# Kernel optimization log

Hardware: AMD Instinct MI355X
Metric: run time of the kernel (lower is better)

Reference implementation:

```python
import math
import jax
import jax.numpy as jnp
from jax import lax

D_MODEL = 1024
BATCH = 8
SEQ = 2048
DEPTH = 1
DEC_BATCH = 128
DEC_SEQ = 1

D_LRU = D_MODEL
LRU_BLOCKS = 16
LRU_BLOCK_W = D_LRU // LRU_BLOCKS
LRU_C = 8.0
SSD_EXPAND = 2
D_SSD = SSD_EXPAND * D_MODEL
SSD_HEAD_DIM = 64
SSD_HEADS = D_SSD // SSD_HEAD_DIM
SSD_GROUPS = 4
SSD_HPG = SSD_HEADS // SSD_GROUPS
SSD_STATE = 128
SSD_CHUNK = 128
SSD_CONV_DIM = D_SSD + 2 * SSD_GROUPS * SSD_STATE
CONV_W = 4
N_IN = 2 * D_LRU + D_SSD + SSD_CONV_DIM + SSD_HEADS + 2 * D_MODEL
LN_EPS = 1e-5
RMS_EPS = 1e-5
DEEPNORM_ALPHA = (2.0 * DEPTH) ** 0.25
DEEPNORM_BETA = (8.0 * DEPTH) ** -0.25


def _layer_norm(x, g, b):
    xf = x.astype(jnp.float32)
    mu = jnp.mean(xf, -1, keepdims=True)
    var = jnp.mean(jnp.square(xf - mu), -1, keepdims=True)
    return ((xf - mu) * lax.rsqrt(var + LN_EPS) * g + b).astype(x.dtype)


def _causal_conv(u, buf, w, b):
    T = u.shape[1]
    up = jnp.concatenate([buf.astype(u.dtype), u], axis=1)
    out = b + w[0] * up[:, 0:T]
    for k in range(1, CONV_W):
        out = out + w[k] * up[:, k:k + T]
    return out, up[:, -(CONV_W - 1):]


def _linear_scan(a, b, h0):
    b = b.at[:, 0].add(a[:, 0] * h0)
    def comb(l, r):
        return (l[0] * r[0], r[0] * l[1] + r[1])
    _, h = lax.associative_scan(comb, (a, b), axis=1)
    return h


def _rg_lru(u, h0, wa, ba, wx, bx, lam, seq_start):
    Bn, T, _ = u.shape
    uf = u.astype(jnp.float32)
    ub = uf.reshape(Bn, T, LRU_BLOCKS, LRU_BLOCK_W)
    r = jax.nn.sigmoid(jnp.einsum('btnk,nkj->btnj', ub, wa).reshape(Bn, T, D_LRU) + ba)
    i = jax.nn.sigmoid(jnp.einsum('btnk,nkj->btnj', ub, wx).reshape(Bn, T, D_LRU) + bx)
    log_a = -LRU_C * r * jax.nn.softplus(-lam.astype(jnp.float32))
    a = jnp.exp(log_a)
    mult = jnp.sqrt(-jnp.expm1(2.0 * log_a))
    if seq_start:
        mult = mult.at[:, 0].set(1.0)
    h = _linear_scan(a, mult * i * uf, h0.astype(jnp.float32))
    return h, h[:, -1]


def _ssd(xh, dt, A, Bm, Cm, h0):
    Bn, T = xh.shape[0], xh.shape[1]
    L = min(SSD_CHUNK, T)
    nc = -(-T // L)
    pad = nc * L - T
    if pad:
        pw = lambda t: jnp.pad(t, [(0, 0), (0, pad)] + [(0, 0)] * (t.ndim - 2))
        xh, dt, Bm, Cm = pw(xh), pw(dt), pw(Bm), pw(Cm)
    xs = (xh.astype(jnp.float32) * dt[..., None]).reshape(Bn, nc, L, SSD_GROUPS, SSD_HPG, SSD_HEAD_DIM)
    a = (dt * A).reshape(Bn, nc, L, SSD_GROUPS, SSD_HPG)
    acs = jnp.transpose(jnp.cumsum(a, axis=2), (0, 1, 3, 4, 2))
    Bc = Bm.astype(jnp.float32).reshape(Bn, nc, L, SSD_GROUPS, SSD_STATE)
    Cc = Cm.astype(jnp.float32).reshape(Bn, nc, L, SSD_GROUPS, SSD_STATE)
    mask = jnp.tril(jnp.ones((L, L), dtype=bool))
    seg = acs[..., :, None] - acs[..., None, :]
    decay = jnp.exp(jnp.where(mask, seg, -jnp.inf))
    cb = jnp.einsum('bclgn,bcsgn->bcgls', Cc, Bc)
    y_diag = jnp.einsum('bcgls,bcghls,bcsghp->bclghp', cb, decay, xs)
    decay_end = jnp.exp(acs[..., -1:] - acs)
    states = jnp.einsum('bclgn,bcghl,bclghp->bcghpn', Bc, decay_end, xs)
    chunk_decay = jnp.exp(acs[..., -1])
    h0g = h0.astype(jnp.float32).reshape(Bn, SSD_GROUPS, SSD_HPG, SSD_HEAD_DIM, SSD_STATE)
    def step(h, inp):
        dec, s = inp
        return dec[..., None, None] * h + s, h
    h_last, h_in = lax.scan(step, h0g, (jnp.moveaxis(chunk_decay, 1, 0), jnp.moveaxis(states, 1, 0)))
    h_in = jnp.moveaxis(h_in, 0, 1)
    y_off = jnp.einsum('bclgn,bcghpn,bcghl->bclghp', Cc, h_in, jnp.exp(acs))
    y = (y_diag + y_off).reshape(Bn, nc * L, SSD_HEADS, SSD_HEAD_DIM)[:, :T]
    return y, h_last.reshape(Bn, SSD_HEADS, SSD_HEAD_DIM, SSD_STATE)


def _gated_rmsnorm(y, z, w):
    g = y.astype(jnp.float32) * jax.nn.silu(z.astype(jnp.float32))
    sh = g.shape
    gg = g.reshape(sh[:-1] + (SSD_GROUPS, D_SSD // SSD_GROUPS))
    gg = gg * lax.rsqrt(jnp.mean(gg * gg, -1, keepdims=True) + RMS_EPS)
    return gg.reshape(sh) * w


def _layer(x, c, lru_h0, lru_buf, ssd_h0, ssd_buf, seq_start,
           w_cond, b_cond, w_in, lru_conv_w, lru_conv_b, lru_wa, lru_ba, lru_wx, lru_bx, lru_lambda,
           ssd_conv_w, ssd_conv_b, ssd_dt_bias, ssd_a_log, ssd_d, ssd_norm_w,
           w_lru_proj, w_ssd_proj, w_out, ln_g, ln_b):
    Bn, T, _ = x.shape
    mod = c @ w_cond + b_cond
    shift, scale, gate = mod[:, :D_MODEL], mod[:, D_MODEL:2 * D_MODEL], mod[:, 2 * D_MODEL:]
    h = x * (1.0 + scale[:, None]) + shift[:, None]
    proj = h @ w_in
    o = 0
    lru_x = proj[..., o:o + D_LRU]; o += D_LRU
    lru_z = proj[..., o:o + D_LRU]; o += D_LRU
    ssd_z = proj[..., o:o + D_SSD]; o += D_SSD
    ssd_xbc = proj[..., o:o + SSD_CONV_DIM]; o += SSD_CONV_DIM
    ssd_dt = proj[..., o:o + SSD_HEADS]; o += SSD_HEADS
    merge_logits = proj[..., o:o + 2 * D_MODEL]
    u, lru_buf_new = _causal_conv(lru_x, lru_buf, lru_conv_w, lru_conv_b)
    hs, lru_h_new = _rg_lru(u, lru_h0, lru_wa, lru_ba, lru_wx, lru_bx, lru_lambda, seq_start)
    y_lru = hs * jax.nn.silu(lru_z.astype(jnp.float32))
    xbc, ssd_buf_new = _causal_conv(ssd_xbc, ssd_buf, ssd_conv_w, ssd_conv_b)
    xbc = jax.nn.silu(xbc)
    xs = xbc[..., :D_SSD].reshape(Bn, T, SSD_HEADS, SSD_HEAD_DIM)
    Bm = xbc[..., D_SSD:D_SSD + SSD_GROUPS * SSD_STATE].reshape(Bn, T, SSD_GROUPS, SSD_STATE)
    Cm = xbc[..., D_SSD + SSD_GROUPS * SSD_STATE:].reshape(Bn, T, SSD_GROUPS, SSD_STATE)
    dt = jax.nn.softplus((ssd_dt + ssd_dt_bias).astype(jnp.float32))
    A = -jnp.exp(ssd_a_log.astype(jnp.float32))
    y, ssd_h_new = _ssd(xs, dt, A, Bm, Cm, ssd_h0)
    y = y + ssd_d[:, None] * xs
    y_ssd = _gated_rmsnorm(y.reshape(Bn, T, D_SSD), ssd_z, ssd_norm_w)
    g = jax.nn.sigmoid(merge_logits.astype(jnp.float32))
    merged = g[..., :D_MODEL] * (y_lru @ w_lru_proj) + g[..., D_MODEL:] * (y_ssd @ w_ssd_proj)
    out = merged @ w_out
    x_new = _layer_norm(DEEPNORM_ALPHA * x + gate[:, None] * out, ln_g, ln_b).astype(x.dtype)
    return x_new, lru_h_new, lru_buf_new, ssd_h_new, ssd_buf_new


def setup_inputs(seed: int = 0) -> dict:
    key = jax.random.key(seed)
    ks = jax.random.split(key, 32)
    f32 = jnp.float32
    nrm = lambda k, shape, s: (jax.random.normal(k, shape, f32) * s)
    Dp = DEPTH
    a_c = jax.random.uniform(ks[20], (Dp, D_LRU), f32, 0.9, 0.999)
    s_l = a_c ** (1.0 / LRU_C)
    lru_lambda = jnp.log(s_l) - jnp.log1p(-s_l)
    dt0 = jnp.exp(jax.random.uniform(ks[21], (Dp, SSD_HEADS), f32, math.log(1e-3), math.log(1e-1)))
    ssd_dt_bias = dt0 + jnp.log(-jnp.expm1(-dt0))
    return {
        "x_prompt": nrm(ks[0], (BATCH, SEQ, D_MODEL), 1.0),
        "x_sample": nrm(ks[1], (DEC_BATCH, DEC_SEQ, D_MODEL), 1.0),
        "state_lru_h": nrm(ks[2], (Dp, DEC_BATCH, D_LRU), 0.5),
        "state_lru_conv": nrm(ks[3], (Dp, DEC_BATCH, CONV_W - 1, D_LRU), 1.0),
        "state_ssd_h": nrm(ks[4], (Dp, DEC_BATCH, SSD_HEADS, SSD_HEAD_DIM, SSD_STATE), 0.1),
        "state_ssd_conv": nrm(ks[5], (Dp, DEC_BATCH, CONV_W - 1, SSD_CONV_DIM), 1.0),
        "c_prompt": nrm(ks[6], (BATCH, D_MODEL), 1.0),
        "c_sample": nrm(ks[7], (DEC_BATCH, D_MODEL), 1.0),
        "w_cond": nrm(ks[8], (Dp, D_MODEL, 3 * D_MODEL), 0.2 * D_MODEL ** -0.5),
        "b_cond": nrm(ks[9], (Dp, 3 * D_MODEL), 0.02),
        "w_in": nrm(ks[10], (Dp, D_MODEL, N_IN), D_MODEL ** -0.5),
        "lru_conv_w": nrm(ks[11], (Dp, CONV_W, D_LRU), CONV_W ** -0.5),
        "lru_conv_b": nrm(ks[12], (Dp, D_LRU), 0.02),
        "lru_wa": nrm(ks[13], (Dp, LRU_BLOCKS, LRU_BLOCK_W, LRU_BLOCK_W), LRU_BLOCK_W ** -0.5),
        "lru_ba": nrm(ks[14], (Dp, D_LRU), 0.02),
        "lru_wx": nrm(ks[15], (Dp, LRU_BLOCKS, LRU_BLOCK_W, LRU_BLOCK_W), LRU_BLOCK_W ** -0.5),
        "lru_bx": nrm(ks[16], (Dp, D_LRU), 0.02),
        "lru_lambda": lru_lambda,
        "ssd_conv_w": nrm(ks[17], (Dp, CONV_W, SSD_CONV_DIM), CONV_W ** -0.5),
        "ssd_conv_b": nrm(ks[18], (Dp, SSD_CONV_DIM), 0.02),
        "ssd_dt_bias": ssd_dt_bias,
        "ssd_a_log": jnp.log(jax.random.uniform(ks[22], (Dp, SSD_HEADS), f32, 1.0, 16.0)),
        "ssd_d": 1.0 + nrm(ks[23], (Dp, SSD_HEADS), 0.1),
        "ssd_norm_w": 1.0 + nrm(ks[24], (Dp, D_SSD), 0.1),
        "w_lru_proj": nrm(ks[25], (Dp, D_LRU, D_MODEL), DEEPNORM_BETA * D_LRU ** -0.5),
        "w_ssd_proj": nrm(ks[26], (Dp, D_SSD, D_MODEL), DEEPNORM_BETA * D_SSD ** -0.5),
        "w_out": nrm(ks[27], (Dp, D_MODEL, D_MODEL), DEEPNORM_BETA * D_MODEL ** -0.5),
        "ln_g": 1.0 + nrm(ks[28], (Dp, D_MODEL), 0.1),
        "ln_b": nrm(ks[29], (Dp, D_MODEL), 0.02),
    }


def reference(x_prompt, x_sample, state_lru_h, state_lru_conv, state_ssd_h, state_ssd_conv,
              c_prompt, c_sample, w_cond, b_cond, w_in, lru_conv_w, lru_conv_b, lru_wa, lru_ba,
              lru_wx, lru_bx, lru_lambda, ssd_conv_w, ssd_conv_b, ssd_dt_bias, ssd_a_log, ssd_d,
              ssd_norm_w, w_lru_proj, w_ssd_proj, w_out, ln_g, ln_b):
    xp, xs = x_prompt, x_sample
    Bp = x_prompt.shape[0]
    dt_ = x_prompt.dtype
    p_lh, p_lc, p_sh, p_sc = [], [], [], []
    s_lh, s_lc, s_sh, s_sc = [], [], [], []
    for l in range(DEPTH):
        weights = (w_cond[l], b_cond[l], w_in[l], lru_conv_w[l], lru_conv_b[l], lru_wa[l], lru_ba[l],
                   lru_wx[l], lru_bx[l], lru_lambda[l], ssd_conv_w[l], ssd_conv_b[l], ssd_dt_bias[l],
                   ssd_a_log[l], ssd_d[l], ssd_norm_w[l], w_lru_proj[l], w_ssd_proj[l], w_out[l],
                   ln_g[l], ln_b[l])
        xp, a1, a2, a3, a4 = _layer(
            xp, c_prompt,
            jnp.zeros((Bp, D_LRU), jnp.float32),
            jnp.zeros((Bp, CONV_W - 1, D_LRU), dt_),
            jnp.zeros((Bp, SSD_HEADS, SSD_HEAD_DIM, SSD_STATE), jnp.float32),
            jnp.zeros((Bp, CONV_W - 1, SSD_CONV_DIM), dt_),
            True, *weights)
        p_lh.append(a1); p_lc.append(a2); p_sh.append(a3); p_sc.append(a4)
        xs, b1, b2, b3, b4 = _layer(
            xs, c_sample, state_lru_h[l], state_lru_conv[l], state_ssd_h[l], state_ssd_conv[l],
            False, *weights)
# ... rest of the reference not shown
```

## Files before the change

kernel.hip:

```cpp
#include <hip/hip_runtime.h>
#include <cstdio>
#include <cstdint>
namespace pg8 {
#define PG8_LAS __attribute__((address_space(3)))
typedef unsigned short bf16_t;
typedef short bf16x8 __attribute__((ext_vector_type(8)));
typedef float f32x4 __attribute__((ext_vector_type(4)));
typedef unsigned u32x4 __attribute__((ext_vector_type(4)));
constexpr int BM = 256, BK = 64, HALF = 128, HTB = HALF * BK * 2  , STAGE_BYTES = 8 * HTB, NXCD = 8, WGM = 8;

__host__ __device__ __forceinline__ int lds_byte(int r, int c) { const int st = (r >> 4) * 2 + (c >> 5), rr = r & 15, cc = c & 31, ob = rr * 64 + cc * 2; return st * 1024 + (ob ^ (((ob >> 9) & 1) << 5)); }
__host__ __device__ __forceinline__ void stage_rc(int b, int& R, int& C) { const int st = b / 1024, sb = b % 1024, swz = sb ^ (((sb >> 9) & 1) << 5); R = (st >> 1) * 16 + swz / 64; C = (st & 1) * 32 + (swz % 64) / 2; }
__host__ __device__ __forceinline__ int perm32(int rho) { const int n = rho >> 4, i = rho & 15; return 8 * (i >> 2) + 4 * n + (i & 3); }

struct Unit { int pm, pn; };
struct Gemm { const bf16_t* A; const bf16_t* Bt; int M, N, K; };

struct StaticOrder {
    int nM, nN, nwg, G, c;
    __host__ __device__ void init(int M, int N, int G_, int c_) { nM = M / BM; nN = N / BM; nwg = nM * nN; G = G_; c = c_; }
    __host__ __device__ bool next(int i, Unit& u) const {
        const long L = (long)i * G + c; if (L >= nwg) return false;
        int wgid = (int)L; { const int q = nwg / NXCD, r = nwg % NXCD, xcd = wgid % NXCD, off = wgid / NXCD; wgid = (xcd < r ? xcd * (q + 1) : r * (q + 1) + (xcd - r) * q) + off; }
        const int nig = WGM * nN, gid = wgid / nig, fm = gid * WGM, gsz = (nM - fm) < WGM ? (nM - fm) : WGM;
// ... 477 lines not shown
            s1 += __shfl(s0, 63);
            acs_last = __shfl(s1, 63);
            tab[lane] = s0; tab[64 + lane] = s1; tab[128 + lane] = dt0; tab[192 + lane] = dt1;
            LDS_WAIT(); CFENCE();
        }
        {
            int t_ = threadIdx.x; LAUNDER(t_);
            const int mat = t_ >> 8, tg = (t_ & 255) >> 4, oc = t_ & 15;
            const int chBC = 2048 + mat * 512 + g * 128 + 8 * oc;
            const unsigned voBC = (unsigned)((8 * tg) * NPAD + C_XBC + chBC) * 2u;
            u32x4 rawBC[11];
#pragma unroll
            for (int i = 0; i < 11; ++i) { const int tok = 8 * tg - 3 + i;
                if (c == 0 && tok < 0) rawBC[i] = (u32x4){0u, 0u, 0u, 0u};
                else rawBC[i] = ldg<u32x4>(PROJ, (R0 + i - 3) * (size_t)(NPAD * 2), voBC); }
            LAS unsigned char* rowp = lds + (mat ? O_CC : O_BC) + (8 * tg) * RS + 16 * oc;
            LAS unsigned char* colp = lds + O_BCT + (8 * oc) * RS + 16 * tg;
            LAS float* tabp = tab + 8 * tg;
#pragma unroll
            for (int hc = 0; hc < 2; ++hc) {
                f32x4 w[4], bv;
#pragma unroll
                for (int k = 0; k < 4; ++k) w[k] = ldg<f32x4>(cw, (size_t)(k * 3072 + 4 * hc) * 4, (unsigned)chBC * 4u);
                bv = ldg<f32x4>(cb, (size_t)(4 * hc) * 4, (unsigned)chBC * 4u);
                float oprev[4]; unsigned colpk[4][4];
#pragma unroll
                for (int j = 0; j < 8; ++j) {
                    float o[4];
#pragma unroll
                    for (int e = 0; e < 4; ++e) {
                        const int ee = 4 * hc + e;
                        float v = bv[e] + w[0][e] * bfx(rawBC[j], ee) + w[1][e] * bfx(rawBC[j + 1], ee) + w[2][e] * bfx(rawBC[j + 2], ee) + w[3][e] * bfx(rawBC[j + 3], ee);
                        o[e] = silu(v); }
                    u32x2 rp; rp.x = pk2(o[0], o[1]); rp.y = pk2(o[2], o[3]);
                    *(LAS u32x2*)(rowp + j * RS + 8 * hc) = rp;
                    if (mat == 0) {
                        const float de = fexp(acs_last - tabp[j]);
#pragma unroll
                        for (int e = 0; e < 4; ++e) { const float sv = o[e] * de; if (j & 1) colpk[e][j >> 1] = pk2(oprev[e], sv); else oprev[e] = sv; }
                    }
                }
                if (mat == 0) {
#pragma unroll
                    for (int e = 0; e < 4; ++e) { u32x4 cp; cp.x = colpk[e][0]; cp.y = colpk[e][1]; cp.z = colpk[e][2]; cp.w = colpk[e][3];
                        *(LAS u32x4*)(colp + (4 * hc + e) * RS) = cp; }
                }
                CFENCE();
            }
        }
        {
            int t_ = threadIdx.x; LAUNDER(t_);
            const int tg4 = t_ >> 4, qc = t_ & 15;
            const int chX = h * 64 + 4 * qc;
            const unsigned voX = (unsigned)((4 * tg4) * NPAD + C_XBC + chX) * 2u;
            u32x2 rawX[7];
#pragma unroll
            for (int i = 0; i < 7; ++i) { const int tok = 4 * tg4 - 3 + i;
                if (c == 0 && tok < 0) rawX[i] = (u32x2){0u, 0u};
                else rawX[i] = ldg<u32x2>(PROJ, (R0 + i - 3) * (size_t)(NPAD * 2), voX); }
            f32x4 w[4], bv;
#pragma unroll
            for (int k = 0; k < 4; ++k) w[k] = ldg<f32x4>(cw, (size_t)(k * 3072) * 4, (unsigned)chX * 4u);
            bv = ldg<f32x4>(cb, 0, (unsigned)chX * 4u);
            const f32x4 dt4 = *(const LAS f32x4*)(tab + 128 + 4 * tg4);
            float o[4][4];
#pragma unroll
            for (int j = 0; j < 4; ++j)
#pragma unroll
                for (int e = 0; e < 4; ++e) {
                    float v = bv[e] + w[0][e] * bfx2(rawX[j], e) + w[1][e] * bfx2(rawX[j + 1], e) + w[2][e] * bfx2(rawX[j + 2], e) + w[3][e] * bfx2(rawX[j + 3], e);
                    o[j][e] = silu(v) * dt4[j]; }
            LAS unsigned char* xp = lds + O_XST + (4 * qc) * RS + 8 * tg4;
#pragma unroll
            for (int e = 0; e < 4; ++e) { u32x2 cp; cp.x = pk2(o[0][e], o[1][e]); cp.y = pk2(o[2][e], o[3][e]);
                *(LAS u32x2*)(xp + e * RS) = cp; }
        }
        __syncthreads();
        f32x4 yacc[4], cbv[8];
        {
            int t_ = threadIdx.x; LAUNDER(t_); const int lane = t_ & 63, fr = lane & 15, fq = lane >> 4;
            const LAS unsigned char* fb = lds + fr * RS + 16 * fq;
            bf16x8 cf[4];
#pragma unroll
            for (int k = 0; k < 4; ++k) cf[k] = *(const LAS bf16x8*)(fb + O_CC + l0 * RS + 64 * k);
#pragma unroll
            for (int i = 0; i < 4; ++i) yacc[i] = (f32x4){0.f, 0.f, 0.f, 0.f};
            if (c > 0) {
#pragma unroll
                for (int pt = 0; pt < 4; ++pt)
#pragma unroll
                    for (int k = 0; k < 4; ++k) yacc[pt] = __builtin_amdgcn_mfma_f32_16x16x32_bf16(*(const LAS bf16x8*)(fb + O_HB + 16 * pt * RS + 64 * k), cf[k], yacc[pt], 0, 0, 0);
                const float ea = fexp(tab[l0 + fr]);
#pragma unroll
                for (int pt = 0; pt < 4; ++pt) yacc[pt] *= ea;
            }
#pragma unroll
            for (int st = 0; st < 8; ++st) { cbv[st] = (f32x4){0.f, 0.f, 0.f, 0.f};
#pragma unroll
                for (int k = 0; k < 4; ++k) cbv[st] = __builtin_amdgcn_mfma_f32_16x16x32_bf16(*(const LAS bf16x8*)(fb + O_BC + 16 * st * RS + 64 * k), cf[k], cbv[st], 0, 0, 0); }
            const float dec = fexp(acs_last);
#pragma unroll
            for (int pt = 0; pt < 4; ++pt) sacc[pt] *= dec;
#pragma unroll
            for (int k = 0; k < 4; ++k) { const bf16x8 bt = *(const LAS bf16x8*)(fb + O_BCT + l0 * RS + 64 * k);
#pragma unroll
                for (int pt = 0; pt < 4; ++pt) sacc[pt] = __builtin_amdgcn_mfma_f32_16x16x32_bf16(bt, *(const LAS bf16x8*)(fb + O_XST + 16 * pt * RS + 64 * k), sacc[pt], 0, 0, 0); }
        }
        __syncthreads();
        {
            int t_ = threadIdx.x; LAUNDER(t_); const int lane = t_ & 63, fr = lane & 15, fq = lane >> 4;
            const int l = l0 + fr; const float acs_l = tab[l], dl = D_h * frcp(tab[128 + l]);
            LAS unsigned char* mrow = lds + O_BC + l * RS + 8 * fq;
#pragma unroll
            for (int st = 0; st < 8; ++st) { const f32x4 as = *(const LAS f32x4*)(tab + 16 * st + 4 * fq);
                float m[4];
#pragma unroll
                for (int r = 0; r < 4; ++r) { const int sidx = 16 * st + 4 * fq + r; float v = cbv[st][r] * fexp(acs_l - as[r]); v = (sidx <= l) ? v : 0.f; m[r] = (sidx == l) ? v + dl : v; }
                u32x2 mp; mp.x = pk2(m[0], m[1]); mp.y = pk2(m[2], m[3]);
                *(LAS u32x2*)(mrow + 32 * st) = mp; }
            LDS_WAIT(); CFENCE();
            const LAS unsigned char* fb = lds + fr * RS + 16 * fq;
            const int kmax = wid >> 1;
            for (int k = 0; k <= kmax; ++k) { const bf16x8 mf = *(const LAS bf16x8*)(fb + O_BC + l0 * RS + 64 * k);
#pragma unroll
                for (int pt = 0; pt < 4; ++pt) yacc[pt] = __builtin_amdgcn_mfma_f32_16x16x32_bf16(*(const LAS bf16x8*)(fb + O_XST + 16 * pt * RS + 64 * k), mf, yacc[pt], 0, 0, 0); }
            const unsigned voZ = (unsigned)(fr * NPAD + C_SZ + h * 64 + 4 * fq) * 2u;
            const unsigned voY = (unsigned)(fr * 2048 + h * 64 + 4 * fq) * 2u, voS = (unsigned)(fr * 32 + h) * 4u;
            float ss = 0.f;
#pragma unroll
            for (int pt = 0; pt < 4; ++pt) {
                const u32x2 zr = ldg<u32x2>(PROJ, (R0 + l0) * (size_t)(NPAD * 2) + 32 * pt, voZ);
                const float g0 = yacc[pt][0] * silu(bflo(zr[0])), g1 = yacc[pt][1] * silu(bfhi(zr[0])), g2 = yacc[pt][2] * silu(bflo(zr[1])), g3 = yacc[pt][3] * silu(bfhi(zr[1]));
                ss += (g0 * g0 + g1 * g1) + (g2 * g2 + g3 * g3);
                u32x2 o; o.x = pk2(g0, g1); o.y = pk2(g2, g3);
                stg<u32x2>(YSSD, (R0 + l0) * (size_t)(2048 * 2) + 32 * pt, voY, o); }
            ss += __shfl_xor(ss, 16); ss += __shfl_xor(ss, 32);
            if (fq == 0) stg<float>(SSQ, (R0 + l0) * 128, voS, ss);
        }
        __syncthreads();
        if (c < 15) {
            int t_ = threadIdx.x; LAUNDER(t_); const int lane = t_ & 63, fr = lane & 15, fq = lane >> 4;
            LAS unsigned char* hp = lds + O_HB + fr * RS + (l0 + 4 * fq) * 2;
#pragma unroll
            for (int pt = 0; pt < 4; ++pt) { u32x2 o; o.x = pk2(sacc[pt][0], sacc[pt][1]); o.y = pk2(sacc[pt][2], sacc[pt][3]);
                *(LAS u32x2*)(hp + 16 * pt * RS) = o; }
        }
    }
    {
        const int lane = threadIdx.x & 63, fr = lane & 15, fq = lane >> 4;
        float* so = a.out + O_SHP + ((size_t)(b * NHEAD + h) * 64) * 128;
#pragma unroll
        for (int pt = 0; pt < 4; ++pt) *(f32x4*)(so + (size_t)(16 * pt + fr) * 128 + l0 + 4 * fq) = sacc[pt];
    }
    __syncthreads();
}

__device__ __forceinline__ void lru_prompt_item(const Args& a, LAS unsigned char* lds, int b, int nb, int half) {
    const int tid = threadIdx.x, lane = tid & 63, wid = __builtin_amdgcn_readfirstlane(tid >> 6), fr = lane & 15, fq = lane >> 4;
    constexpr int US = 144;
    LAS unsigned char* ub = lds;
    LAS unsigned char* gwl = lds + 18432;
    LAS unsigned char* uf = lds + 27648;
    LAS float* tot = (LAS float*)(lds + 46080);
    const bf16_t* PROJ = (const bf16_t*)(a.ws + WS_PROJ); bf16_t* YLRU = (bf16_t*)(a.ws + WS_YLRU);
    const bf16_t* GWT = (const bf16_t*)(a.ws + WS_GWT) + (size_t)nb * 8192;
    { const int r = tid >> 3, ck = tid & 7; const int srow = r < 32 ? half * 32 + r : 64 + half * 32 + (r - 32);
        *(LAS u32x4*)(gwl + r * US + 16 * ck) = *(const u32x4*)(GWT + (size_t)srow * 64 + 8 * ck); }
    const int tg = tid >> 4, qc = tid & 15;
    const int chq = nb * 64 + 4 * qc;
    f32x4 cwv[4], cbv;
#pragma unroll
    for (int k = 0; k < 4; ++k) cwv[k] = *(const f32x4*)(a.in[I_LCW] + k * 1024 + chq);
    cbv = *(const f32x4*)(a.in[I_LCB] + chq);
    float ba[2], bx[2], cl[2], carry[2];
#pragma unroll
    for (int ci = 0; ci < 2; ++ci) { const int ch = nb * 64 + half * 32 + 16 * ci + fr; ba[ci] = a.in[I_LBA][ch]; bx[ci] = a.in[I_LBX][ch]; cl[ci] = -8.0f * softplus_acc(-a.in[I_LAM][ch]); carry[ci] = 0.f; }
    const int t0w = 16 * wid;
    for (int c = 0; c < 16; ++c) {
        const size_t R0 = (size_t)b * TSEQ + 128 * c;
        u32x2 raw[7];
#pragma unroll
        for (int i = 0; i < 7; ++i) { const int tok = 4 * tg - 3 + i;
            if (c == 0 && tok < 0) raw[i] = (u32x2){0u, 0u};
            else raw[i] = *(const u32x2*)(PROJ + (R0 + tok) * NPAD + C_LX + chq); }
        bf16_t zr[2][4];
#pragma unroll
        for (int ci = 0; ci < 2; ++ci)
#pragma unroll
            for (int r = 0; r < 4; ++r) zr[ci][r] = PROJ[(R0 + t0w + 4 * fq + r) * NPAD + C_LZ + nb * 64 + half * 32 + 16 * ci + fr];
        {
            float o[4][4];
#pragma unroll
            for (int j = 0; j < 4; ++j)
#pragma unroll
                for (int e = 0; e < 4; ++e) o[j][e] = cbv[e] + cwv[0][e] * bfx2(raw[j], e) + cwv[1][e] * bfx2(raw[j + 1], e) + cwv[2][e] * bfx2(raw[j + 2], e) + cwv[3][e] * bfx2(raw[j + 3], e);
#pragma unroll
            for (int j = 0; j < 4; ++j) { u32x2 p; p.x = pk2(o[j][0], o[j][1]); p.y = pk2(o[j][2], o[j][3]);
                *(LAS u32x2*)(ub + (4 * tg + j) * US + 8 * qc) = p;
                if ((qc >> 3) == half) *(LAS f32x4*)(uf + (4 * tg + j) * US + 16 * (qc & 7)) = (f32x4){o[j][0], o[j][1], o[j][2], o[j][3]}; }
        }
        __syncthreads();
        f32x4 ga[4];
#pragma unroll
        for (int jt = 0; jt < 4; ++jt) { ga[jt] = (f32x4){0.f, 0.f, 0.f, 0.f};
#pragma unroll
            for (int k = 0; k < 2; ++k) ga[jt] = __builtin_amdgcn_mfma_f32_16x16x32_bf16(ldfrag(ub, US, t0w, 32 * k, fr, fq), ldfrag(gwl, US, 16 * jt, 32 * k, fr, fq), ga[jt], 0, 0, 0); }
        float Ar[2][4], Br[2][4];
#pragma unroll
        for (int ci = 0; ci < 2; ++ci) {
            float Aacc = 1.f, Bacc = 0.f;
#pragma unroll
            for (int r = 0; r < 4; ++r) {
                const float u = *(const LAS float*)(uf + (t0w + 4 * fq + r) * US + 4 * (16 * ci + fr));
                const float rg = sigm(ga[ci][r] + ba[ci]), ig = sigm(ga[2 + ci][r] + bx[ci]);
                const float la = cl[ci] * rg, av = fexp(la);
                float mult = sqrtf(neg_expm1(2.0f * la));
                if (c == 0 && wid == 0 && fq == 0 && r == 0) mult = 1.0f;
                const float bb = mult * ig * u;
                Bacc = av * Bacc + bb; Aacc = av * Aacc; Ar[ci][r] = Aacc; Br[ci][r] = Bacc; }
        }
        float Ap[2], Bp[2];
#pragma unroll
        for (int ci = 0; ci < 2; ++ci) { Ap[ci] = 1.f; Bp[ci] = 0.f;
#pragma unroll
            for (int k = 0; k < 3; ++k) { const float Ak = __shfl(Ar[ci][3], 16 * k + fr), Bk = __shfl(Br[ci][3], 16 * k + fr); if (k < fq) { Bp[ci] = Ak * Bp[ci] + Bk; Ap[ci] = Ak * Ap[ci]; } }
            if (fq == 3) { LAS float* tp = tot + (((c & 1) * 8 + wid) * 32 + 16 * ci + fr) * 2; tp[0] = Ar[ci][3] * Ap[ci]; tp[1] = Ar[ci][3] * Bp[ci] + Br[ci][3]; } }
        __syncthreads();
#pragma unroll
        for (int ci = 0; ci < 2; ++ci) {
            float hin = carry[ci], hw = 0.f;
#pragma unroll
            for (int w = 0; w < 8; ++w) { const LAS float* tp = tot + (((c & 1) * 8 + w) * 32 + 16 * ci + fr) * 2; if (w == wid) hw = hin; hin = tp[0] * hin + tp[1]; }
            carry[ci] = hin;
            const float hs = Ap[ci] * hw + Bp[ci];
            const int ch = half * 32 + 16 * ci + fr;
#pragma unroll
            for (int r = 0; r < 4; ++r) { const float hv = Ar[ci][r] * hs + Br[ci][r];
                const float y = hv * silu(bf1(zr[ci][r]));
                YLRU[(R0 + t0w + 4 * fq + r) * 1024 + nb * 64 + ch] = (bf16_t)(pk2(y, 0.f) & 0xffffu); }
        }
    }
    if (wid == 0 && fq == 0) {
#pragma unroll
        for (int ci = 0; ci < 2; ++ci) a.out[O_LHP + (size_t)b * 1024 + nb * 64 + half * 32 + 16 * ci + fr] = carry[ci];
    }
    __syncthreads();
}

__device__ __forceinline__ void ssd_sample_item(const Args& a, LAS unsigned char* lds, int b, int h) {
    const int tid = threadIdx.x, lane = tid & 63;
    const int g = h >> 3; const size_t row = (size_t)MP + b;
    LAS float* sv = (LAS float*)lds;
    LAS float* sg = sv + 384;
    const bf16_t* PROJ = (const bf16_t*)(a.ws + WS_PROJ); bf16_t* YSSD = (bf16_t*)(a.ws + WS_YSSD);
    if (tid < 320) {
        const int cch = tid < 64 ? h * 64 + tid : (tid < 192 ? 2048 + g * 128 + (tid - 64) : 2560 + g * 128 + (tid - 192));
        const float* buf = a.in[I_SSC] + (size_t)b * 3 * 3072 + cch; const float* cw = a.in[I_SCW] + cch;
        float v = a.in[I_SCB][cch] + cw[0] * buf[0] + cw[3072] * buf[3072] + cw[2 * 3072] * buf[2 * 3072] + cw[3 * 3072] * bf1(PROJ[row * NPAD + C_XBC + cch]);
        sv[tid] = silu(v);
    } else if (tid < 384) sv[tid] = bf1(PROJ[row * NPAD + C_SZ + h * 64 + (tid - 320)]);
    const float dts = softplus_acc(((const float*)(a.ws + WS_DT))[row * 32 + h] + a.in[I_DTB][h]);
    const float dA = expf(dts * -expf(a.in[I_ALOG][h])), D_h = a.in[I_SD][h];
    __syncthreads();
    const int l32 = tid & 31, prow = tid >> 5, n0 = 4 * l32;
    const float* hin = a.in[I_SSH] + ((size_t)(b * NHEAD + h) * 64) * 128; float* hout = a.out + O_SHS + ((size_t)(b * NHEAD + h) * 64) * 128;
    const f32x4 Bv = *(const LAS f32x4*)(sv + 64 + n0), Cv = *(const LAS f32x4*)(sv + 192 + n0);
    f32x4 h0[4];
#pragma unroll
    for (int ps = 0; ps < 4; ++ps) h0[ps] = *(const f32x4*)(hin + (size_t)(ps * 16 + prow) * 128 + n0);
#pragma unroll
    for (int ps = 0; ps < 4; ++ps) { const int pp = ps * 16 + prow; const float xv = sv[pp], xdt = dts * xv;
        const f32x4 hn = h0[ps] * dA + Bv * xdt;
        *(f32x4*)(hout + (size_t)pp * 128 + n0) = hn;
        float part = (hn[0] * Cv[0] + hn[1] * Cv[1]) + (hn[2] * Cv[2] + hn[3] * Cv[3]);
#pragma unroll
        for (int o = 1; o < 32; o <<= 1) part += __shfl_xor(part, o);
        if (l32 == 0) { const float y = part + D_h * xv; const float gv = y * silu(sv[320 + pp]);
            YSSD[row * 2048 + h * 64 + pp] = (bf16_t)(pk2(gv, 0.f) & 0xffffu); sg[pp] = gv * gv; } }
    __syncthreads();
    if (tid < 64) { const float s = wave_sum(sg[lane]); if (lane == 0) ((float*)(a.ws + WS_SSQ))[row * 32 + h] = s; }
    __syncthreads();
}

__device__ __forceinline__ void lru_sample_item(const Args& a, int b, int nb, int lane) {
    const int ch = nb * 64 + lane; const size_t row = (size_t)MP + b;
    const bf16_t* PROJ = (const bf16_t*)(a.ws + WS_PROJ); bf16_t* YLRU = (bf16_t*)(a.ws + WS_YLRU);
    const float* buf = a.in[I_SLC] + (size_t)b * 3 * 1024 + ch; const float* cw = a.in[I_LCW] + ch;
    const float px = bf1(PROJ[row * NPAD + C_LX + ch]);
    const float b0 = buf[0], b1 = buf[1024], b2 = buf[2048];
    const float u = a.in[I_LCB][ch] + cw[0] * b0 + cw[1024] * b1 + cw[2048] * b2 + cw[3072] * px;
    float gr = a.in[I_LBA][ch], gi = a.in[I_LBX][ch];
    const float* wa = a.in[I_LWA] + (size_t)nb * 4096 + lane; const float* wx = a.in[I_LWX] + (size_t)nb * 4096 + lane;
#pragma unroll 8
    for (int k = 0; k < 64; ++k) { const float uk = __shfl(u, k); gr += uk * wa[k * 64]; gi += uk * wx[k * 64]; }
    const float rg = sigm(gr), ig = sigm(gi);
    const float la = -8.0f * softplus_acc(-a.in[I_LAM][ch]) * rg, av = fexp(la), mult = sqrtf(neg_expm1(2.0f * la));
    const float hv = av * a.in[I_SLH][(size_t)b * 1024 + ch] + mult * ig * u;
    a.out[O_LHS + (size_t)b * 1024 + ch] = hv;
    const float y = hv * silu(bf1(PROJ[row * NPAD + C_LZ + ch]));
    YLRU[row * 1024 + ch] = (bf16_t)(pk2(y, 0.f) & 0xffffu);
    float* lc = a.out + O_LCS + (size_t)b * 3 * 1024 + ch; lc[0] = b1; lc[1024] = b2; lc[2048] = px;
}

__device__ __forceinline__ void p3_mixers(const Args& a, LAS unsigned char* lds) {
    const int tid = threadIdx.x, lane = tid & 63, wid = __builtin_amdgcn_readfirstlane(tid >> 6);
    const int G = gridDim.x, bx = blockIdx.x;
#ifndef P3_SUB
#define P3_SUB 31
#endif
    if (P3_SUB & 1) for (int it = bx; it < 256; it += G) { const int xcd = it & 7, slot = it >> 3, pair = xcd * 4 + (slot >> 3); ssd_prompt_item(a, lds, pair >> 2, (pair & 3) * 8 + (slot & 7)); }
    if (P3_SUB & 2) for (int it = bx; it < 256; it += G) lru_prompt_item(a, lds, it >> 5, (it >> 1) & 15, it & 1);
    if (P3_SUB & 4) for (int it = bx; it < NB_S * NHEAD; it += G) ssd_sample_item(a, lds, it >> 5, it & 31);
    const int gw = bx * 8 + wid, NGW = G * 8;
    if (P3_SUB & 8) for (int it = gw; it < NB_S * 16; it += NGW) lru_sample_item(a, it >> 4, it & 15, lane);
    if (!(P3_SUB & 16)) return;
    const bf16_t* PROJ = (const bf16_t*)(a.ws + WS_PROJ);
    const int gt = bx * 512 + tid, NGT = G * 512;
    for (int i = gt; i < NB_P * 3 * 1024; i += NGT) { const int bb = i / 3072, j = (i / 1024) % 3, c = i & 1023; a.out[O_LCP + i] = bf1(PROJ[((size_t)bb * TSEQ + 2045 + j) * NPAD + C_LX + c]); }
    for (int i = gt; i < NB_P * 3 * 3072; i += NGT) { const int bb = i / 9216, j = (i / 3072) % 3, c = i % 3072; a.out[O_SCP + i] = bf1(PROJ[((size_t)bb * TSEQ + 2045 + j) * NPAD + C_XBC + c]); }
    for (int i = gt; i < NB_S * 3 * 3072; i += NGT) { const int bb = i / 9216, j = (i / 3072) % 3, c = i % 3072;
        a.out[O_SCS + i] = j < 2 ? a.in[I_SSC][(size_t)bb * 9216 + (j + 1) * 3072 + c] : bf1(PROJ[((size_t)MP + bb) * NPAD + C_XBC + c]); }
}

__device__ __forceinline__ void p6_layernorm(const Args& a) {
    const int tid = threadIdx.x, lane = tid & 63, wid = __builtin_amdgcn_readfirstlane(tid >> 6);
    const int gw = blockIdx.x * 8 + wid, NGW = gridDim.x * 8;
    const float* lg = a.in[I_LNG]; const float* lb = a.in[I_LNB];
    for (int row = gw; row < MTOT; row += NGW) {
        float* p = a.out + (size_t)row * D;
        f32x4 v[4]; float s = 0.f;
#pragma unroll
        for (int j = 0; j < 4; ++j) { v[j] = *(const f32x4*)(p + 4 * lane + 256 * j); s += (v[j][0] + v[j][1]) + (v[j][2] + v[j][3]); }
        const float mean = wave_sum(s) * (1.f / D); float s2 = 0.f;
#pragma unroll
        for (int j = 0; j < 4; ++j) { v[j] = v[j] - mean; s2 += (v[j][0] * v[j][0] + v[j][1] * v[j][1]) + (v[j][2] * v[j][2] + v[j][3] * v[j][3]); }
        const float rstd = __builtin_amdgcn_rsqf(wave_sum(s2) * (1.f / D) + LN_EPS);
#pragma unroll
        for (int j = 0; j < 4; ++j) { const int c = 4 * lane + 256 * j; const f32x4 gv = *(const f32x4*)(lg + c), bv = *(const f32x4*)(lb + c);
            *(f32x4*)(p + c) = v[j] * rstd * gv + bv; }
    }
}

__global__ void __launch_bounds__(512, 2) fwd(Args args) {
    extern __shared__ __attribute__((aligned(16))) unsigned char lds_raw[];
    LAS unsigned char* lds = (LAS unsigned char*)lds_raw;
    volatile LAS unsigned* MISC = (volatile LAS unsigned*)(lds + MISC_OFF);
    const int tid = threadIdx.x;
    if (tid < 64) MISC[tid] = 0u;
    __syncthreads();
    unsigned* ctl = (unsigned*)(args.ws + WS_CTL);
    XcdBarrier bar; bar.bar = ctl + 1024; bar.x = 0; bar.st = nullptr;
    if (N_LAUNCHES == 1) bar = xcd_barrier_post(ctl + 1024, MISC + 8);
    const int lo = args.ph_lo, hi = args.ph_hi;
#ifndef ONLY_PHASE
#define ONLY_PHASE -1
#endif
#define IN(k) ((ONLY_PHASE < 0 || ONLY_PHASE == (k)) && lo <= (k) && (k) < hi)
#define SEAM(k) do { if (IN(k) && IN((k) + 1)) xcd_barrier(bar); } while (0)
    const int G = gridDim.x;
    if (IN(0)) { p0_prep(args, lds); } SEAM(0);
    if (IN(1)) { p1_modulate(args); } SEAM(1);
    if (IN(2)) {
        pg8::Gemm g{(const pg8::bf16_t*)(args.ws + WS_H), (const pg8::bf16_t*)(args.ws + WS_WIN), MPAD, NPAD, 1024};
        pg8::StaticOrder S; S.init(MPAD, NPAD, G, (int)blockIdx.x);
        EpiProj E{(bf16_t*)(args.ws + WS_PROJ), (float*)(args.ws + WS_DT)};
        pg8::gemm_phase<EpiProj, pg8::StaticOrder, true, true>(lds, g, S, E);
    } SEAM(2);
    if (IN(3)) { p3_mixers(args, lds); } SEAM(3);
    if (IN(4)) {
        pg8::StaticOrder S; S.init(MPAD, 1024, G, (int)blockIdx.x);
        { pg8::Gemm g{(const pg8::bf16_t*)(args.ws + WS_YLRU), (const pg8::bf16_t*)(args.ws + WS_WLRU), MPAD, 1024, 1024};
          EpiLruT E{(bf16_t*)(args.ws + WS_TBUF), (const bf16_t*)(args.ws + WS_PROJ)};
          pg8::gemm_phase<EpiLruT, pg8::StaticOrder, true, true>(lds, g, S, E); }
        VM_WAIT(); __syncthreads();
        { pg8::Gemm g{(const pg8::bf16_t*)(args.ws + WS_YSSD), (const pg8::bf16_t*)(args.ws + WS_WSSD), MPAD, 1024, 2048};
          EpiMerge E{(bf16_t*)(args.ws + WS_H), (const bf16_t*)(args.ws + WS_TBUF), (const bf16_t*)(args.ws + WS_PROJ), (const float*)(args.ws + WS_SSQ)};
          pg8::gemm_phase<EpiMerge, pg8::StaticOrder, true, true>(lds, g, S, E); }
    } SEAM(4);
    if (IN(5)) {
        pg8::Gemm g{(const pg8::bf16_t*)(args.ws + WS_H), (const pg8::bf16_t*)(args.ws + WS_WOUT), MPAD, 1024, 1024};
        pg8::StaticOrder S; S.init(MPAD, 1024, G, (int)blockIdx.x);
        EpiOut E{args.out, args.in[I_XP], args.in[I_XS], (const float*)(args.ws + WS_MOD)};
        pg8::gemm_phase<EpiOut, pg8::StaticOrder, true, true>(lds, g, S, E);
    } SEAM(5);
    if (IN(6)) { p6_layernorm(args); }
#undef IN
#undef SEAM
}

extern "C" void kernel_launch(void* const* d_in, const int* in_sizes, int n_in, void* d_out, int out_size, void* d_ws, size_t ws_size, hipStream_t stream) {
    static int grid = 0;
    if (grid == 0) {
        if (n_in != 29 || (size_t)out_size != O_END || ws_size < WS_END) { fprintf(stderr, "kernel_launch: unexpected shapes: n_in %d out %d ws %zu (need %zu)\n", n_in, out_size, ws_size, (size_t)WS_END); grid = -1; return; }
        int dev = 0, cus = 0, per_cu = 0;
        if (hipGetDevice(&dev) != hipSuccess || hipDeviceGetAttribute(&cus, hipDeviceAttributeMultiprocessorCount, dev) != hipSuccess) { grid = -1; return; }
        if (hipFuncSetAttribute((const void*)fwd, hipFuncAttributeMaxDynamicSharedMemorySize, LDS_BYTES) != hipSuccess) { fprintf(stderr, "kernel_launch: hipFuncSetAttribute failed\n"); grid = -1; return; }
        if (hipOccupancyMaxActiveBlocksPerMultiprocessor(&per_cu, (const void*)fwd, 512, LDS_BYTES) != hipSuccess || per_cu < 1) { fprintf(stderr, "kernel_launch: occupancy query says %d blocks per CU\n", per_cu); (void)hipGetLastError(); per_cu = 1; }
        grid = cus;
    }
    if (grid < 0) return;
    (void)hipMemsetAsync((char*)d_ws + WS_CTL, 0, CTL_ZERO_BYTES, stream);
    Args a{};
    for (int i = 0; i < 29; ++i) a.in[i] = (const float*)d_in[i];
    a.out = (float*)d_out; a.ws = (unsigned char*)d_ws;
    if (N_LAUNCHES == 1) {
        a.ph_lo = 0; a.ph_hi = N_PHASES;
        void* kargs[] = {&a};
        hipError_t e = hipLaunchCooperativeKernel((const void*)fwd, dim3(grid), dim3(512), kargs, LDS_BYTES, stream);
        if (e != hipSuccess) fprintf(stderr, "kernel_launch: cooperative launch failed: %s (grid %d)\n", hipGetErrorString(e), grid);
    } else {
        for (int ph = 0; ph < N_PHASES; ++ph) { a.ph_lo = ph; a.ph_hi = ph + 1; hipLaunchKernelGGL(fwd, dim3(grid), dim3(512), LDS_BYTES, stream, a); }
    }
}
```

Before: 1.143 ms.

## Split decode rows out of output GEMMs into small split-K MFMA tasks

The output-projection and merge GEMMs in phases 4 and 5 now cover only the prompt rows (MP) rather than the padded total. The 128 decode rows go through new dedicated routines that use 16x16 MFMA tiles with split-K across waves and an LDS reduction. This removes the padding waste of 256-row GEMM tiles for the small sample group. It also adds REP_PHASE/REP_SUB macros that repeat a phase for timing experiments; these are off by default. The sample path now needs its own fused epilogue for the merge gates, RMS scale and residual, which could diverge from the main epilogues.

```diff
diff --git a/kernel.hip b/kernel.hip
--- a/kernel.hip
+++ b/kernel.hip
@@ -803,24 +803,85 @@
     float* lc = a.out + O_LCS + (size_t)b * 3 * 1024 + ch; lc[0] = b1; lc[1024] = b2; lc[2048] = px;
 }
 
-__device__ __forceinline__ void p3_mixers(const Args& a, LAS unsigned char* lds) {
-    const int tid = threadIdx.x, lane = tid & 63, wid = __builtin_amdgcn_readfirstlane(tid >> 6);
-    const int G = gridDim.x, bx = blockIdx.x;
 #ifndef P3_SUB
 #define P3_SUB 31
 #endif
-    if (P3_SUB & 1) for (int it = bx; it < 256; it += G) { const int xcd = it & 7, slot = it >> 3, pair = xcd * 4 + (slot >> 3); ssd_prompt_item(a, lds, pair >> 2, (pair & 3) * 8 + (slot & 7)); }
-    if (P3_SUB & 2) for (int it = bx; it < 256; it += G) lru_prompt_item(a, lds, it >> 5, (it >> 1) & 15, it & 1);
-    if (P3_SUB & 4) for (int it = bx; it < NB_S * NHEAD; it += G) ssd_sample_item(a, lds, it >> 5, it & 31);
+#ifndef REP_SUB
+#define REP_SUB 31
+#endif
+__device__ __forceinline__ void p3_mixers(const Args& a, LAS unsigned char* lds, const int sub) {
+    const int tid = threadIdx.x, lane = tid & 63, wid = __builtin_amdgcn_readfirstlane(tid >> 6);
+    const int G = gridDim.x, bx = blockIdx.x;
+    if (sub & 1) for (int it = bx; it < 256; it += G) { const int xcd = it & 7, slot = it >> 3, pair = xcd * 4 + (slot >> 3); ssd_prompt_item(a, lds, pair >> 2, (pair & 3) * 8 + (slot & 7)); }
+    if (sub & 2) for (int it = bx; it < 256; it += G) lru_prompt_item(a, lds, it >> 5, (it >> 1) & 15, it & 1);
+    if (sub & 4) for (int it = bx; it < NB_S * NHEAD; it += G) ssd_sample_item(a, lds, it >> 5, it & 31);
     const int gw = bx * 8 + wid, NGW = G * 8;
-    if (P3_SUB & 8) for (int it = gw; it < NB_S * 16; it += NGW) lru_sample_item(a, it >> 4, it & 15, lane);
-    if (!(P3_SUB & 16)) return;
+    if (sub & 8) for (int it = gw; it < NB_S * 16; it += NGW) lru_sample_item(a, it >> 4, it & 15, lane);
+    if (!(sub & 16)) return;
     const bf16_t* PROJ = (const bf16_t*)(a.ws + WS_PROJ);
     const int gt = bx * 512 + tid, NGT = G * 512;
     for (int i = gt; i < NB_P * 3 * 1024; i += NGT) { const int bb = i / 3072, j = (i / 1024) % 3, c = i & 1023; a.out[O_LCP + i] = bf1(PROJ[((size_t)bb * TSEQ + 2045 + j) * NPAD + C_LX + c]); }
     for (int i = gt; i < NB_P * 3 * 3072; i += NGT) { const int bb = i / 9216, j = (i / 3072) % 3, c = i % 3072; a.out[O_SCP + i] = bf1(PROJ[((size_t)bb * TSEQ + 2045 + j) * NPAD + C_XBC + c]); }
     for (int i = gt; i < NB_S * 3 * 3072; i += NGT) { const int bb = i / 9216, j = (i / 3072) % 3, c = i % 3072;
         a.out[O_SCS + i] = j < 2 ? a.in[I_SSC][(size_t)bb * 9216 + (j + 1) * 3072 + c] : bf1(PROJ[((size_t)MP + bb) * NPAD + C_XBC + c]); }
+}
+
+__device__ __forceinline__ float ms8(const float* p) { const f32x4 a = *(const f32x4*)p, b = *(const f32x4*)(p + 4); return ((a[0] + a[1]) + (a[2] + a[3]) + (b[0] + b[1]) + (b[2] + b[3])) * (1.0f / 512.0f) + RMS_EPS; }
+__device__ __forceinline__ void p4_sample(const Args& a, LAS unsigned char* lds) {
+    const int tid = threadIdx.x, lane = tid & 63, wid = __builtin_amdgcn_readfirstlane(tid >> 6), fr = lane & 15, fq = lane >> 4;
+    const int ct = wid & 1, kq = wid >> 1;
+    LAS float* red = (LAS float*)lds;
+    const bf16_t* YLRU = (const bf16_t*)(a.ws + WS_YLRU); const bf16_t* YSSD = (const bf16_t*)(a.ws + WS_YSSD);
+    const bf16_t* WLRU = (const bf16_t*)(a.ws + WS_WLRU); const bf16_t* WSSD = (const bf16_t*)(a.ws + WS_WSSD);
+    const bf16_t* PROJ = (const bf16_t*)(a.ws + WS_PROJ); const float* SSQ = (const float*)(a.ws + WS_SSQ); bf16_t* MG = (bf16_t*)(a.ws + WS_H);
+    for (int task = blockIdx.x; task < 256; task += gridDim.x) {
+        const int rt = task >> 5, cg = task & 31, row0 = MP + 16 * rt, col0 = 32 * cg + 16 * ct;
+        f32x4 pa = (f32x4){0.f, 0.f, 0.f, 0.f}, pb = (f32x4){0.f, 0.f, 0.f, 0.f};
+        const bf16_t* ap = YLRU + (size_t)(row0 + fr) * 1024 + 256 * kq + 8 * fq; const bf16_t* bp = WLRU + (size_t)(col0 + fr) * 1024 + 256 * kq + 8 * fq;
+#pragma unroll
+        for (int s = 0; s < 8; ++s) pa = __builtin_amdgcn_mfma_f32_16x16x32_bf16(*(const bf16x8*)(ap + 32 * s), *(const bf16x8*)(bp + 32 * s), pa, 0, 0, 0);
+        const bf16_t* ap2 = YSSD + (size_t)(row0 + fr) * 2048 + 512 * kq + 8 * fq; const bf16_t* bp2 = WSSD + (size_t)(col0 + fr) * 2048 + 512 * kq + 8 * fq;
+#pragma unroll
+        for (int s = 0; s < 16; ++s) pb = __builtin_amdgcn_mfma_f32_16x16x32_bf16(*(const bf16x8*)(ap2 + 32 * s), *(const bf16x8*)(bp2 + 32 * s), pb, 0, 0, 0);
+#pragma unroll
+        for (int r = 0; r < 4; ++r) pb[r] *= __builtin_amdgcn_rsqf(ms8(SSQ + (size_t)(row0 + 4 * fq + r) * 32 + 8 * kq));
+        *(LAS f32x4*)(red + ((wid * 2 + 0) * 64 + lane) * 4) = pa; *(LAS f32x4*)(red + ((wid * 2 + 1) * 64 + lane) * 4) = pb;
+        __syncthreads();
+        if (tid < 128) {
+            f32x4 sa = (f32x4){0.f, 0.f, 0.f, 0.f}, sb = sa;
+#pragma unroll
+            for (int q = 0; q < 4; ++q) { const int w = q * 2 + wid; sa += *(const LAS f32x4*)(red + ((w * 2 + 0) * 64 + lane) * 4); sb += *(const LAS f32x4*)(red + ((w * 2 + 1) * 64 + lane) * 4); }
+#pragma unroll
+            for (int r = 0; r < 4; ++r) { const size_t row = row0 + 4 * fq + r; const int col = 32 * cg + 16 * wid + fr;
+                const float gA = sigm(bf1(PROJ[row * NPAD + C_MG + col])), gB = sigm(bf1(PROJ[row * NPAD + C_MG + 1024 + col]));
+                MG[row * 1024 + col] = (bf16_t)(pk2(gA * sa[r] + gB * sb[r], 0.f) & 0xffffu); }
+        }
+        __syncthreads();
+    }
+}
+__device__ __forceinline__ void p5_sample(const Args& a, LAS unsigned char* lds) {
+    const int tid = threadIdx.x, lane = tid & 63, wid = __builtin_amdgcn_readfirstlane(tid >> 6), fr = lane & 15, fq = lane >> 4;
+    const int ct = wid & 1, kq = wid >> 1;
+    LAS float* red = (LAS float*)lds;
+    const bf16_t* MG = (const bf16_t*)(a.ws + WS_H); const bf16_t* WOUT = (const bf16_t*)(a.ws + WS_WOUT); const float* MOD = (const float*)(a.ws + WS_MOD);
+    for (int task = blockIdx.x; task < 256; task += gridDim.x) {
+        const int rt = task >> 5, cg = task & 31, row0 = MP + 16 * rt, col0 = 32 * cg + 16 * ct;
+        f32x4 pa = (f32x4){0.f, 0.f, 0.f, 0.f};
+        const bf16_t* ap = MG + (size_t)(row0 + fr) * 1024 + 256 * kq + 8 * fq; const bf16_t* bp = WOUT + (size_t)(col0 + fr) * 1024 + 256 * kq + 8 * fq;
+#pragma unroll
+        for (int s = 0; s < 8; ++s) pa = __builtin_amdgcn_mfma_f32_16x16x32_bf16(*(const bf16x8*)(ap + 32 * s), *(const bf16x8*)(bp + 32 * s), pa, 0, 0, 0);
+        *(LAS f32x4*)(red + (wid * 64 + lane) * 4) = pa;
+        __syncthreads();
+        if (tid < 128) {
+            f32x4 sa = (f32x4){0.f, 0.f, 0.f, 0.f};
+#pragma unroll
+            for (int q = 0; q < 4; ++q) sa += *(const LAS f32x4*)(red + (((q * 2 + wid)) * 64 + lane) * 4);
+#pragma unroll
+            for (int r = 0; r < 4; ++r) { const int rs = row0 - MP + 4 * fq + r; const int col = 32 * cg + 16 * wid + fr;
+                a.out[(size_t)(MP + rs) * D + col] = ALPHA * a.in[I_XS][(size_t)rs * D + col] + MOD[(size_t)(8 + rs) * 3072 + 2048 + col] * sa[r]; }
+        }
+        __syncthreads();
+    }
 }
 
 __device__ __forceinline__ void p6_layernorm(const Args& a) {
@@ -859,28 +920,38 @@
 #define IN(k) ((ONLY_PHASE < 0 || ONLY_PHASE == (k)) && lo <= (k) && (k) < hi)
 #define SEAM(k) do { if (IN(k) && IN((k) + 1)) xcd_barrier(bar); } while (0)
     const int G = gridDim.x;
-    if (IN(0)) { p0_prep(args, lds); } SEAM(0);
-    if (IN(1)) { p1_modulate(args); } SEAM(1);
-    if (IN(2)) {
+#ifndef REP_PHASE
+#define REP_PHASE -1
+#endif
+#define NREP(k) ((REP_PHASE == (k)) ? 2 : 1)
+    if (IN(0)) { for (int rp = 0; rp < NREP(0); ++rp) { p0_prep(args, lds); __syncthreads(); } } SEAM(0);
+    if (IN(1)) { for (int rp = 0; rp < NREP(1); ++rp) p1_modulate(args); } SEAM(1);
+    if (IN(2)) for (int rp = 0; rp < NREP(2); ++rp) {
         pg8::Gemm g{(const pg8::bf16_t*)(args.ws + WS_H), (const pg8::bf16_t*)(args.ws + WS_WIN), MPAD, NPAD, 1024};
         pg8::StaticOrder S; S.init(MPAD, NPAD, G, (int)blockIdx.x);
         EpiProj E{(bf16_t*)(args.ws + WS_PROJ), (float*)(args.ws + WS_DT)};
         pg8::gemm_phase<EpiProj, pg8::StaticOrder, true, true>(lds, g, S, E);
     } SEAM(2);
-    if (IN(3)) { p3_mixers(args, lds); } SEAM(3);
-    if (IN(4)) {
-        pg8::StaticOrder S; S.init(MPAD, 1024, G, (int)blockIdx.x);
-        { pg8::Gemm g{(const pg8::bf16_t*)(args.ws + WS_YLRU), (const pg8::bf16_t*)(args.ws + WS_WLRU), MPAD, 1024, 1024};
+    if (IN(3)) { p3_mixers(args, lds, P3_SUB);
+#if REP_PHASE == 3
+        __syncthreads(); p3_mixers(args, lds, REP_SUB);
+#endif
+    } SEAM(3);
+    if (IN(4)) for (int rp = 0; rp < NREP(4); ++rp) {
+        p4_sample(args, lds);
+        pg8::StaticOrder S; S.init(MP, 1024, G, (int)blockIdx.x);
+        { pg8::Gemm g{(const pg8::bf16_t*)(args.ws + WS_YLRU), (const pg8::bf16_t*)(args.ws + WS_WLRU), MP, 1024, 1024};
           EpiLruT E{(bf16_t*)(args.ws + WS_TBUF), (const bf16_t*)(args.ws + WS_PROJ)};
           pg8::gemm_phase<EpiLruT, pg8::StaticOrder, true, true>(lds, g, S, E); }
         VM_WAIT(); __syncthreads();
-        { pg8::Gemm g{(const pg8::bf16_t*)(args.ws + WS_YSSD), (const pg8::bf16_t*)(args.ws + WS_WSSD), MPAD, 1024, 2048};
+        { pg8::Gemm g{(const pg8::bf16_t*)(args.ws + WS_YSSD), (const pg8::bf16_t*)(args.ws + WS_WSSD), MP, 1024, 2048};
           EpiMerge E{(bf16_t*)(args.ws + WS_H), (const bf16_t*)(args.ws + WS_TBUF), (const bf16_t*)(args.ws + WS_PROJ), (const float*)(args.ws + WS_SSQ)};
           pg8::gemm_phase<EpiMerge, pg8::StaticOrder, true, true>(lds, g, S, E); }
     } SEAM(4);
-    if (IN(5)) {
-        pg8::Gemm g{(const pg8::bf16_t*)(args.ws + WS_H), (const pg8::bf16_t*)(args.ws + WS_WOUT), MPAD, 1024, 1024};
-        pg8::StaticOrder S; S.init(MPAD, 1024, G, (int)blockIdx.x);
+    if (IN(5)) for (int rp = 0; rp < NREP(5); ++rp) {
+        p5_sample(args, lds);
+        pg8::Gemm g{(const pg8::bf16_t*)(args.ws + WS_H), (const pg8::bf16_t*)(args.ws + WS_WOUT), MP, 1024, 1024};
+        pg8::StaticOrder S; S.init(MP, 1024, G, (int)blockIdx.x);
         EpiOut E{args.out, args.in[I_XP], args.in[I_XS], (const float*)(args.ws + WS_MOD)};
         pg8::gemm_phase<EpiOut, pg8::StaticOrder, true, true>(lds, g, S, E);
     } SEAM(5);
```

Measured after the change: 1.045 ms. -8.6%, faster.
